# Performance work log

Measured on AMD Instinct MI355X. Metric: run time of the kernel, lower is better.

Reference implementation:

```python
import jax, jax.numpy as jnp
from jax import lax

D_MODEL = 1024
BATCH = 2
SEQ = 16384
DEPTH = 1

R_HEADS = 8
R_HEAD_DIM = 64
R_WIDTH = R_HEADS * R_HEAD_DIM
DECAY_LORA = 64
ICLR_LORA = 64
GATE_LORA = 160
LNX_EPS = 64e-5
R_COLS = 3 * R_WIDTH + DECAY_LORA + ICLR_LORA + GATE_LORA
N_Q_HEADS = 8
N_KV_HEADS = 2
GQA = N_Q_HEADS // N_KV_HEADS
HEAD_DIM = 64
N_WIDTH = N_Q_HEADS * HEAD_DIM
KV_WIDTH = N_KV_HEADS * HEAD_DIM
N_COLS = N_WIDTH + 6 * KV_WIDTH + 3 * N_Q_HEADS
CMP_BLOCK = 32
CMP_STRIDE = 16
CMP_HIDDEN = 256
SEL_BLOCK = 64
SEL_TOPK = 16
WINDOW = 512
Q_BLOCK = 128
ROPE_THETA = 500000.0
ROT_DIM = HEAD_DIM // 4
IN_COLS = R_COLS + N_COLS
MIX_WIDTH = R_WIDTH + N_WIDTH
D_FF = ((8 * D_MODEL + 3 * 256 - 1) // (3 * 256)) * 256
NORM_EPS = 1e-6
MASK = -1e30
FORCE = 1e6


def rms_norm(x, g):
    xf = x.astype(jnp.float32)
    y = xf * lax.rsqrt(jnp.mean(xf * xf, axis=-1, keepdims=True) + NORM_EPS)
    return (y * g.astype(jnp.float32)).astype(x.dtype)


def partial_rope(x, pos):
    half = ROT_DIM // 2
    inv_freq = jnp.power(jnp.float32(ROPE_THETA), -jnp.arange(half, dtype=jnp.float32) * 2.0 / ROT_DIM)
    ang = pos.astype(jnp.float32)[..., None] * inv_freq
    cos = jnp.cos(ang)[:, :, None, :]
    sin = jnp.sin(ang)[:, :, None, :]
    xf = x.astype(jnp.float32)
    x1 = xf[..., :half]
    x2 = xf[..., half:ROT_DIM]
    out = jnp.concatenate([x1 * cos - x2 * sin, x2 * cos + x1 * sin, xf[..., ROT_DIM:]], axis=-1)
    return out.astype(x.dtype)


def rwkv7_group(cols, mu_shift, w0, w2, a0, a2, g2, k_k, k_a, r_k, lnx_w, lnx_b):
    B, S, _ = cols.shape
    f32 = jnp.float32
    prev = jnp.pad(cols, ((0, 0), (1, 0), (0, 0)))[:, :-1]
    cols = cols + (prev - cols) * mu_shift
    o = 0
    r = cols[..., o:o + R_WIDTH]; o += R_WIDTH
    k = cols[..., o:o + R_WIDTH]; o += R_WIDTH
    v = cols[..., o:o + R_WIDTH]; o += R_WIDTH
    w_lat = cols[..., o:o + DECAY_LORA]; o += DECAY_LORA
    a_lat = cols[..., o:o + ICLR_LORA]; o += ICLR_LORA
    g_lat = cols[..., o:o + GATE_LORA]

    w = -jax.nn.softplus(-(w0 + jnp.tanh(w_lat) @ w2).astype(f32)) - 0.5
    decay = jnp.exp(-jnp.exp(w))
    a = jax.nn.sigmoid((a0 + a_lat @ a2).astype(f32))
    g = jax.nn.sigmoid(g_lat) @ g2
    kk = (k * k_k).astype(f32)
    k_mod = k.astype(f32) * (1.0 + (a - 1.0) * k_a.astype(f32))

    heads = lambda t: t.astype(f32).reshape(B, S, R_HEADS, R_HEAD_DIM)
    kk = heads(kk)
    kk = kk / jnp.maximum(jnp.sqrt(jnp.sum(kk * kk, axis=-1, keepdims=True)), 1e-12)
    rh, kh, vh, ah, wh = heads(r), heads(k_mod), heads(v), heads(a), heads(decay)

    def step(state, inp):
        r_t, w_t, k_t, v_t, an_t, b_t = inp
        sa = jnp.einsum('bhvk,bhk->bhv', state, an_t)
        state = state * w_t[:, :, None, :] + sa[..., None] * b_t[:, :, None, :] + v_t[..., None] * k_t[:, :, None, :]
        return state, jnp.einsum('bhvk,bhk->bhv', state, r_t)

    seq_first = lambda t: jnp.moveaxis(t, 1, 0)
    state0 = jnp.zeros((B, R_HEADS, R_HEAD_DIM, R_HEAD_DIM), f32)
    xs = (seq_first(rh), seq_first(wh), seq_first(kh), seq_first(vh), seq_first(-kk), seq_first(kk * ah))
    _, y = lax.scan(step, state0, xs)
    y = jnp.moveaxis(y, 0, 1)

    mean = jnp.mean(y, axis=-1, keepdims=True)
    var = jnp.mean(jnp.square(y - mean), axis=-1, keepdims=True)
    y = ((y - mean) * lax.rsqrt(var + LNX_EPS)).reshape(B, S, R_WIDTH) * lnx_w + lnx_b
    bonus = jnp.sum(rh * kh * r_k.astype(f32), axis=-1, keepdims=True) * vh
    y = (y + bonus.reshape(B, S, R_WIDTH)) * g
    return y.astype(cols.dtype)


def compress(t, pe, w1, b1, w2):
    B, Hk, S, D = t.shape
    n_blk = S // CMP_STRIDE
    n_sub = CMP_BLOCK // CMP_STRIDE
    n_cmp = n_blk - n_sub + 1
    blocks = t.reshape(B, Hk, n_blk, CMP_STRIDE, D)
    win = jnp.concatenate([blocks[:, :, i:i + n_cmp] for i in range(n_sub)], axis=3)
    win = (win + pe).reshape(B, Hk, n_cmp, CMP_BLOCK * D)
    return jax.nn.silu(win @ w1 + b1) @ w2


def nsa_group(cols, positions, pe_k, wk1, bk1, wk2, pe_v, wv1, bv1, wv2):
    B, S, _ = cols.shape
    f32 = jnp.float32
    scale = HEAD_DIM ** -0.5
    q = partial_rope(cols[..., :N_WIDTH].reshape(B, S, N_Q_HEADS, HEAD_DIM), positions)
    q = q.reshape(B, S, N_KV_HEADS, GQA, HEAD_DIM).transpose(0, 2, 3, 1, 4)

    def kv(i, rope):
        o = N_WIDTH + i * KV_WIDTH
        t = cols[..., o:o + KV_WIDTH].reshape(B, S, N_KV_HEADS, HEAD_DIM)
        if rope:
            t = partial_rope(t, positions)
        return t.transpose(0, 2, 1, 3)

    k_cmp, v_cmp = kv(0, False), kv(1, False)
    k_slc, v_slc = kv(2, True), kv(3, True)
    k_win, v_win = kv(4, True), kv(5, True)
    gates = jax.nn.sigmoid(cols[..., N_WIDTH + 6 * KV_WIDTH:].reshape(B, S, N_KV_HEADS, GQA, 3))
    gates = gates.transpose(0, 2, 3, 1, 4)

    kc = compress(k_cmp, pe_k, wk1, bk1, wk2)
    vc = compress(v_cmp, pe_v, wv1, bv1, wv2)
    n_cmp = kc.shape[2]
    pos_c = positions[:, CMP_BLOCK - 1::CMP_STRIDE][:, :n_cmp]
    kc = partial_rope(kc.transpose(0, 2, 1, 3), pos_c).transpose(0, 2, 1, 3)
    cmp_end = jnp.arange(n_cmp) * CMP_STRIDE + CMP_BLOCK - 1

    n_sel = S // SEL_BLOCK
    n_top = min(SEL_TOPK, n_sel)
    ks_blocks = k_slc.reshape(B, N_KV_HEADS, n_sel, SEL_BLOCK, HEAD_DIM)
    vs_blocks = v_slc.reshape(B, N_KV_HEADS, n_sel, SEL_BLOCK, HEAD_DIM)
    c_start = jnp.arange(n_cmp)[:, None] * CMP_STRIDE
    s_start = jnp.arange(n_sel)[None, :] * SEL_BLOCK
    cover = ((c_start < s_start + SEL_BLOCK) & (c_start + CMP_BLOCK > s_start)).astype(f32)
    sel_ids = jnp.arange(n_sel)
    bidx = jnp.arange(B)[:, None, None, None]
    hidx = jnp.arange(N_KV_HEADS)[None, :, None, None]

    kw_pad = jnp.pad(k_win, ((0, 0), (0, 0), (WINDOW, 0), (0, 0)))
    vw_pad = jnp.pad(v_win, ((0, 0), (0, 0), (WINDOW, 0), (0, 0)))

    def q_block(qb):
        start = qb * Q_BLOCK
        t = start + jnp.arange(Q_BLOCK)
        qq = lax.dynamic_slice_in_dim(q, start, Q_BLOCK, axis=3)
        gg = lax.dynamic_slice_in_dim(gates, start, Q_BLOCK, axis=3)

        s = jnp.einsum('bkgqd,bknd->bkgqn', qq, kc).astype(f32) * scale
        valid = cmp_end[None, :] <= t[:, None]
        p = jax.nn.softmax(jnp.where(valid, s, MASK), axis=-1)
        p = jnp.where(valid, p, 0.0)
        o_cmp = jnp.einsum('bkgqn,bknd->bkgqd', p.astype(vc.dtype), vc)

        imp = jnp.sum(p, axis=2) @ cover
        cur = t // SEL_BLOCK
        forced = (sel_ids[None] == 0) | (sel_ids[None] == cur[:, None]) | (sel_ids[None] == cur[:, None] - 1)
        score = jnp.where(forced, FORCE, jnp.where(sel_ids[None] <= cur[:, None], imp, MASK))
        _, idx = lax.top_k(score, n_top)
        k_sel = ks_blocks[bidx, hidx, idx]
        v_sel = vs_blocks[bidx, hidx, idx]
        tok = idx[..., None] * SEL_BLOCK + jnp.arange(SEL_BLOCK)
        valid = (tok <= t[:, None, None])[:, :, None]
        s = jnp.einsum('bkgqd,bkqjld->bkgqjl', qq, k_sel).astype(f32) * scale
        s = jnp.where(valid, s, MASK).reshape(B, N_KV_HEADS, GQA, Q_BLOCK, n_top * SEL_BLOCK)
        p = jax.nn.softmax(s, axis=-1).reshape(B, N_KV_HEADS, GQA, Q_BLOCK, n_top, SEL_BLOCK)
        o_sel = jnp.einsum('bkgqjl,bkqjld->bkgqd', p.astype(v_sel.dtype), v_sel)

        kw = lax.dynamic_slice_in_dim(kw_pad, start, WINDOW + Q_BLOCK, axis=2)
        vw = lax.dynamic_slice_in_dim(vw_pad, start, WINDOW + Q_BLOCK, axis=2)
        kpos = start - WINDOW + jnp.arange(WINDOW + Q_BLOCK)
        valid = (kpos[None] <= t[:, None]) & (kpos[None] > t[:, None] - WINDOW) & (kpos[None] >= 0)
        s = jnp.einsum('bkgqd,bksd->bkgqs', qq, kw).astype(f32) * scale
        p = jax.nn.softmax(jnp.where(valid, s, MASK), axis=-1)
        o_win = jnp.einsum('bkgqs,bksd->bkgqd', p.astype(vw.dtype), vw)

        o = gg[..., 0:1] * o_cmp + gg[..., 1:2] * o_sel + gg[..., 2:3] * o_win
        return o.astype(cols.dtype)

    out = lax.map(q_block, jnp.arange(S // Q_BLOCK))
    out = jnp.moveaxis(out, 0, 3).reshape(B, N_KV_HEADS, GQA, S, HEAD_DIM)
    return out.transpose(0, 3, 1, 2, 4).reshape(B, S, N_WIDTH)


def swiglu(x, w_gate, w_up, w_down):
    return (jax.nn.silu(x @ w_gate) * (x @ w_up)) @ w_down


def setup_inputs(seed: int = 0) -> dict:
    key = jax.random.key(seed)
    ks = iter(jax.random.split(key, 40))
    f32 = jnp.float32
    L = DEPTH
    nrm = lambda shape, s: jax.random.normal(next(ks), shape, f32) * s
    uni = lambda shape, lo, hi: jax.random.uniform(next(ks), shape, f32, lo, hi)
    x = nrm((BATCH, SEQ, D_MODEL), 1.0)
    positions = (jax.random.randint(next(ks), (BATCH, 1), 0, 4096, jnp.int32)
                 + jnp.arange(SEQ, dtype=jnp.int32)[None, :])
    return {
        "x": x,
        "positions": positions,
        "norm_mix": 1.0 + nrm((L, D_MODEL), 0.02),
        "w_in": nrm((L, D_MODEL, IN_COLS), D_MODEL ** -0.5),
        "mu_shift": uni((L, R_COLS), 0.0, 1.0),
        "w0": uni((L, R_WIDTH), -6.0, -1.0),
        "w2": nrm((L, DECAY_LORA, R_WIDTH), 0.1),
        "a0": nrm((L, R_WIDTH), 0.1),
        "a2": nrm((L, ICLR_LORA, R_WIDTH), 0.1),
        "g2": nrm((L, GATE_LORA, R_WIDTH), GATE_LORA ** -0.5),
        "k_k": 0.85 + nrm((L, R_WIDTH), 0.05),
        "k_a": 1.0 + nrm((L, R_WIDTH), 0.05),
        "r_k": nrm((L, R_HEADS, R_HEAD_DIM), 0.1),
        "lnx_w": 1.0 + nrm((L, R_WIDTH), 0.02),
        "lnx_b": nrm((L, R_WIDTH), 0.01),
        "pe_k": nrm((L, CMP_BLOCK, HEAD_DIM), 0.1),
        "wk1": nrm((L, CMP_BLOCK * HEAD_DIM, CMP_HIDDEN), (CMP_BLOCK * HEAD_DIM) ** -0.5),
        "bk1": nrm((L, CMP_HIDDEN), 0.01),
        "wk2": nrm((L, CMP_HIDDEN, HEAD_DIM), CMP_HIDDEN ** -0.5),
        "pe_v": nrm((L, CMP_BLOCK, HEAD_DIM), 0.1),
        "wv1": nrm((L, CMP_BLOCK * HEAD_DIM, CMP_HIDDEN), (CMP_BLOCK * HEAD_DIM) ** -0.5),
        "bv1": nrm((L, CMP_HIDDEN), 0.01),
        "wv2": nrm((L, CMP_HIDDEN, HEAD_DIM), CMP_HIDDEN ** -0.5),
        "w_out": nrm((L, MIX_WIDTH, D_MODEL), MIX_WIDTH ** -0.5),
        "norm_ffn": 1.0 + nrm((L, D_MODEL), 0.02),
        "w_gate": nrm((L, D_MODEL, D_FF), D_MODEL ** -0.5),
        "w_up": nrm((L, D_MODEL, D_FF), D_MODEL ** -0.5),
        "w_down": nrm((L, D_FF, D_MODEL), D_FF ** -0.5),
        "norm_final": 1.0 + nrm((D_MODEL,), 0.02),
    }

# ... rest of the reference not shown
```

## Files before the change

### kernel.hip

```cpp
#include <hip/hip_runtime.h>
#include <hip/hip_cooperative_groups.h>
#include <cstdio>
namespace cg = cooperative_groups;

#ifndef MK_SINGLE
#define MK_SINGLE 1
#endif

#define DI __device__ __forceinline__
typedef unsigned short bf16_t;
typedef short bf16x8 __attribute__((ext_vector_type(8)));
typedef float f32x16 __attribute__((ext_vector_type(16)));
typedef __bf16 bf2_t __attribute__((ext_vector_type(2)));
typedef float f2_t __attribute__((ext_vector_type(2)));

constexpr int T_ = 32768, S_ = 16384;
constexpr int PLD = 3200;
constexpr int QC = 1856, KVC = 2368, GC = 3136;
constexpr int DFF = 2816;
constexpr int NTHR = 256;
constexpr float QSC = 0.125f * 1.4426950408889634f;

#define MFMA32(a, b, c) __builtin_amdgcn_mfma_f32_32x32x16_bf16((a), (b), (c), 0, 0, 0)

// ... 11 lines not shown
#pragma unroll
    for (int o = 32; o; o >>= 1) v += __shfl_xor(v, o);
    return v;
}
DI float sigmoidf_(float x) { return 1.f / (1.f + __expf(-x)); }
DI int crow(int reg, int h) { return (reg & 3) + 8 * (reg >> 2) + 4 * h; }

struct P {
    const float* x; const int* pos; const float *norm_mix, *w_in, *mu, *w0, *w2, *a0, *a2, *g2, *k_k, *k_a, *r_k, *lnx_w, *lnx_b,
        *pe_k, *wk1, *bk1, *wk2, *pe_v, *wv1, *bv1, *wv2, *w_out, *norm_ffn, *w_gate, *w_up, *w_down, *norm_final;
    float* out;
    bf16_t *WinT, *WoutT, *WguT, *WdnT, *w2T, *a2T, *g2T, *w1T, *wc2T;
    float *b1p, *cosT, *sinT;
    unsigned* counter; unsigned* bar;
    bf16_t *A, *proj, *stream;
    bf16_t* gbuf; float* yraw; bf16_t *vT, *hid, *kc, *vcT;
};

DI float tr_val(const P& p, int job, int k, int n) {
    switch (job) {
    case 0: { int c = n < 1824 ? n : ((n >= 1856 && n < 3160) ? n - 32 : -1); return c >= 0 ? p.w_in[(size_t)k * 3128 + c] : 0.f; }
    case 1: return p.w_out[k * 1024 + n];
    case 2: { int q = n >> 6, r = n & 63; return r < 32 ? p.w_gate[(size_t)k * DFF + q * 32 + r] : p.w_up[(size_t)k * DFF + q * 32 + r - 32]; }
    case 3: return p.w_down[(size_t)k * 1024 + n];
    case 4: return p.w2[k * 512 + n];
    case 5: return p.a2[k * 512 + n];
    case 6: return p.g2[k * 512 + n];
    case 7: return p.wk1[k * 256 + n];
    case 8: return p.wv1[k * 256 + n];
    case 9: return n < 64 ? p.wk2[k * 64 + n] : 0.f;
    default: return n < 64 ? p.wv2[k * 64 + n] : 0.f;
// ... 64 lines not shown
    const int row = idx * 4 + (tidx() >> 6), lane = tidx() & 63;
    const float4* sp = (const float4*)(src + (size_t)row * 1024);
    float4 v[4]; float ss = 0.f;
#pragma unroll
    for (int i = 0; i < 4; ++i) { v[i] = sp[lane + 64 * i]; ss += v[i].x * v[i].x + v[i].y * v[i].y + v[i].z * v[i].z + v[i].w * v[i].w; }
    ss = wave_sum(ss);
    const float rs = rsqrtf(ss * (1.f / 1024.f) + 1e-6f);
#pragma unroll
    for (int i = 0; i < 4; ++i) {
        const float4 gv = ((const float4*)g)[lane + 64 * i];
        uint2 o; o.x = pack2(v[i].x * rs * gv.x, v[i].y * rs * gv.y); o.y = pack2(v[i].z * rs * gv.z, v[i].w * rs * gv.w);
        *(uint2*)(dst + (size_t)row * 1024 + (lane + 64 * i) * 4) = o;
    }
}
DI void phase0(const P& p, char* smem) {
    if (blockIdx.x == 0 && tidx() == 0) *p.counter = 0u;
    constexpr int NTR = 3480, NB1 = 32, NCS = 1024, NXN = 8192;
    for (int it = blockIdx.x; it < NTR + NB1 + NCS + NXN; it += gridDim.x) {
        if (it < NTR) tr_item(p, it, (float*)smem);
        else if (it < NTR + NB1) b1_item(p, it - NTR);
        else if (it < NTR + NB1 + NCS) cs_item(p, it - NTR - NB1);
        else rms_item(p.x, p.norm_mix, p.A, it - NTR - NB1 - NCS);
    }
}

struct AFPlain { const bf16_t* A; int lda; DI uint4 load(int row, int k) const { return *(const uint4*)(A + (size_t)row * lda + k); } };
struct AFCmp {
    const bf16_t* base;
    DI uint4 load(int r, int k) const { int tok = 16 * r + (k >> 6); tok = tok < S_ ? tok : S_ - 1; return *(const uint4*)(base + (size_t)tok * PLD + (k & 63)); }
};

// ... 273 lines not shown
        const float inv = 1.f / fmaxf(sqrtf(ss), 1e-12f);
#pragma unroll
        for (int e = 0; e < 8; ++e) { kk[e] *= inv; bb[e] = kk[e] * av[e]; }
        bf16_t* sp = p.stream + ((size_t)((b * 8 + h) * S_ + s) * 6) * 64 + cgp * 8;
        *(uint4*)(sp) = pack8(om); *(uint4*)(sp + 64) = pack8(km); *(uint4*)(sp + 128) = pack8(kk);
        *(uint4*)(sp + 192) = pack8(bb); *(uint4*)(sp + 256) = pack8(r); *(uint4*)(sp + 320) = pack8(v);
        *(uint4*)(p.gbuf + (size_t)gi * 512 + cb) = pack8(gg);
    }
    __syncthreads();
    }
}

DI void rope_item(const P& p, int idx, char* smem) {
    const int tt0 = idx * 64, tid = tidx();
    bf16_t* vtile = (bf16_t*)smem;
    __syncthreads();
#pragma unroll 1
    for (int it = 0; it < 2; ++it) {
        const int item = tid + it * 256, tok = item >> 3, head = item & 7, gi = tt0 + tok;
        bf16_t* ptr = p.proj + (size_t)gi * PLD + QC + head * 64;
        const float4 c0 = *(const float4*)(p.cosT + (size_t)gi * 8), c1 = *(const float4*)(p.cosT + (size_t)gi * 8 + 4);
        const float4 s0 = *(const float4*)(p.sinT + (size_t)gi * 8), s1 = *(const float4*)(p.sinT + (size_t)gi * 8 + 4);
        const float cc[8] = {c0.x, c0.y, c0.z, c0.w, c1.x, c1.y, c1.z, c1.w}, sn[8] = {s0.x, s0.y, s0.z, s0.w, s1.x, s1.y, s1.z, s1.w};
        float a[8], b[8];
        unpack8(*(const uint4*)ptr, a); unpack8(*(const uint4*)(ptr + 8), b);
#pragma unroll
        for (int e = 0; e < 8; ++e) { const float x1 = a[e], x2 = b[e]; a[e] = (x1 * cc[e] - x2 * sn[e]) * QSC; b[e] = (x2 * cc[e] + x1 * sn[e]) * QSC; }
        *(uint4*)ptr = pack8(a); *(uint4*)(ptr + 8) = pack8(b);
#pragma unroll
        for (int q = 2; q < 8; ++q) {
// ... 2 lines not shown
            for (int e = 0; e < 8; ++e) a[e] *= QSC;
            *(uint4*)(ptr + q * 8) = pack8(a);
        }
    }
    {
        const int tok = tid >> 2, sel = (tid >> 1) & 1, hk = tid & 1, gi = tt0 + tok;
        const float4 c0 = *(const float4*)(p.cosT + (size_t)gi * 8), c1 = *(const float4*)(p.cosT + (size_t)gi * 8 + 4);
        const float4 s0 = *(const float4*)(p.sinT + (size_t)gi * 8), s1 = *(const float4*)(p.sinT + (size_t)gi * 8 + 4);
        const float cc[8] = {c0.x, c0.y, c0.z, c0.w, c1.x, c1.y, c1.z, c1.w}, sn[8] = {s0.x, s0.y, s0.z, s0.w, s1.x, s1.y, s1.z, s1.w};
        float a[8], b[8];
        {
            bf16_t* ptr = p.proj + (size_t)gi * PLD + KVC + (sel ? 4 : 2) * 128 + hk * 64;
            unpack8(*(const uint4*)ptr, a); unpack8(*(const uint4*)(ptr + 8), b);
#pragma unroll
            for (int e = 0; e < 8; ++e) { const float x1 = a[e], x2 = b[e]; a[e] = x1 * cc[e] - x2 * sn[e]; b[e] = x2 * cc[e] + x1 * sn[e]; }
            *(uint4*)ptr = pack8(a); *(uint4*)(ptr + 8) = pack8(b);
        }
        {
            const bf16_t* ptr = p.proj + (size_t)gi * PLD + KVC + (sel ? 5 : 3) * 128 + hk * 64;
            bf16_t* vt = vtile + (size_t)((sel * 2 + hk) * 64) * 72 + tok;
            unpack8(*(const uint4*)ptr, a); unpack8(*(const uint4*)(ptr + 8), b);
#pragma unroll
            for (int e = 0; e < 8; ++e) { const float x1 = a[e], x2 = b[e]; a[e] = x1 * cc[e] - x2 * sn[e]; b[e] = x2 * cc[e] + x1 * sn[e]; }
#pragma unroll
            for (int e = 0; e < 8; ++e) { vt[e * 72] = f2bf(a[e]); vt[(8 + e) * 72] = f2bf(b[e]); }
#pragma unroll
            for (int q = 2; q < 8; ++q) {
                const uint4 u = *(const uint4*)(ptr + q * 8);
                const unsigned w[4] = {u.x, u.y, u.z, u.w};
#pragma unroll
                for (int e = 0; e < 4; ++e) { vt[(q * 8 + 2 * e) * 72] = (bf16_t)(w[e] & 0xffffu); vt[(q * 8 + 2 * e + 1) * 72] = (bf16_t)(w[e] >> 16); }
            }
        }
    }
    __syncthreads();
    const int b = tt0 >> 14, s0 = tt0 & (S_ - 1);
#pragma unroll
    for (int i = 0; i < 8; ++i) {
        const int c = tid + i * 256, grp = c >> 9, d = (c >> 3) & 63, ch = c & 7, sel = grp >> 1, hk = grp & 1;
        const uint4 u = *(const uint4*)&vtile[(size_t)(grp * 64 + d) * 72 + ch * 8];
        *(uint4*)(p.vT + ((size_t)((sel * 4 + b * 2 + hk) * 64 + d)) * S_ + s0 + ch * 8) = u;
    }
}

DI void phase2(const P& p, char* smem) {
    for (int it = blockIdx.x; it < 128 + 512 + 1024; it += gridDim.x) {
        if (it < 128) {
            const int kv = it >> 6, bhk = (it >> 4) & 3, mt = (it >> 1) & 7, nt = it & 1, b = bhk >> 1, hk = bhk & 1;
            AFCmp af{p.proj + (size_t)(b * S_) * PLD + KVC + kv * 128 + hk * 64};
            EpiHid ep{p.hid + (size_t)((kv * 4 + bhk) * 1024) * 256, p.b1p + kv * 256};
            gemm_tile<1>(af, p.w1T + (size_t)(kv * 256 + nt * 128) * 2048, 2048, mt * 128, nt * 128, ep, smem);
        } else if (it < 640) rope_item(p, it - 128, smem);
        else rwkv_prep(p, it - 640, smem);
    }
}
DI void phase3(const P& p, char* smem) {
    for (int it = blockIdx.x; it < 64; it += gridDim.x) {
        const int kv = it >> 5, bhk = (it >> 3) & 3, mt = it & 7, b = bhk >> 1;
        AFPlain af{p.hid + (size_t)((kv * 4 + bhk) * 1024) * 256, 256};
        if (kv == 0) { EpiKc ep{p.kc + (size_t)bhk * 1024 * 64, p.cosT, p.sinT, b * S_}; gemm_tile<1>(af, p.wc2T, 256, mt * 128, 0, ep, smem); }
        else { EpiVc ep{p.vcT + (size_t)bhk * 64 * 1024, smem}; gemm_tile<1>(af, p.wc2T + 128 * 256, 256, mt * 128, 0, ep, smem); }
    }
}

template <int CTRL> DI float dpp_add(float x) { return x + __int_as_float(__builtin_amdgcn_mov_dpp(__float_as_int(x), CTRL, 0xF, 0xF, true)); }
DI float red16(float x) { x = dpp_add<0xB1>(x); x = dpp_add<0x4E>(x); x = dpp_add<0x141>(x); x = dpp_add<0x140>(x); return x; }

DI void cvt_store(const uint4 u, const bool isom, float* d) {
    float f0 = bflo(u.x), f1 = bfhi(u.x), f2 = bflo(u.y), f3 = bfhi(u.y), f4 = bflo(u.z), f5 = bfhi(u.z), f6 = bflo(u.w), f7 = bfhi(u.w);
    if (isom) { f0 = 1.f - f0; f1 = 1.f - f1; f2 = 1.f - f2; f3 = 1.f - f3; f4 = 1.f - f4; f5 = 1.f - f5; f6 = 1.f - f6; f7 = 1.f - f7; }
    *(float4*)d = make_float4(f0, f1, f2, f3); *(float4*)(d + 4) = make_float4(f4, f5, f6, f7);
}
DI void scan_unit(const P& p, int su, char* smem) {
    const int xcd = su & 7, kq = su >> 3, bh = xcd * 2 + (kq >> 3), oct = kq & 7, b = bh >> 3, h = bh & 7;
    const int tid = tidx(), wave = tid >> 6, lane = tid & 63;
    float* buf = (float*)smem;
    float* ypb = (float*)(smem + 49152);
// ... 213 lines not shown
        PIPE_WAIT(B)
        PIPE_STORES(B)
        __syncthreads();
        const int jnnn = jnn >= 0 ? next(jnn) : -1;
        PIPE_LOADS(B, (jnnn >= 0 ? jnnn : jn))
        comp(jn);
        if (jnn < 0) break;
        j = jnn; jn = jnnn;
    }
    asm volatile("s_waitcnt vmcnt(0)" : "+v"(Ak0), "+v"(Ak1), "+v"(Av0), "+v"(Av1), "+v"(Bk0), "+v"(Bk1), "+v"(Bv0), "+v"(Bv1));
#undef PIPE_LOADS
#undef PIPE_WAIT
#undef PIPE_STORES
}

DI void attn_unit(const P& p, int u, char* smem) {
    AttnSmem& sm = *(AttnSmem*)smem;
    const int tid = tidx(), wave = tid >> 6, lane = tid & 63, rr = lane & 31, hh = lane >> 5;
    const int tile = 511 - (u >> 2), bhk = u & 3, b = bhk >> 1, hk = bhk & 1, t0 = tile * 32;
    const int tokl = wave * 8 + (rr >> 2), t = t0 + tokl, g = rr & 3, head = hk * 4 + g;
    const size_t tokg = (size_t)b * S_ + t;
    uint4* qs = &sm.q[wave * 256 + lane];
#pragma unroll
    for (int ks = 0; ks < 4; ++ks) qs[ks * 64] = *(const uint4*)(p.proj + tokg * PLD + QC + head * 64 + ks * 16 + hh * 8);
#define GATE(i) sigmoidf_(__uint_as_float((unsigned)p.proj[((size_t)b * S_ + t) * PLD + GC + head * 3 + (i)] << 16))
#pragma unroll
    for (int i = 0; i < 8; ++i) *(float4*)&sm.imp[(tid + i * 256) * 4] = make_float4(0.f, 0.f, 0.f, 0.f);
    sm.selbits[tid] = 0u;
    f32x16 o[2];
#pragma unroll
// ... 64 lines not shown
    }
    __syncthreads();
    if (tid < 8) sm.bunion[tid] = sm.wunion[tid] | sm.wunion[8 + tid] | sm.wunion[16 + tid] | sm.wunion[24 + tid];
    __syncthreads();
    {
        const float g0 = GATE(0);
#pragma unroll
        for (int dt = 0; dt < 2; ++dt)
#pragma unroll
            for (int i = 0; i < 16; ++i) { park[(dt * 16 + i) * 64] = g0 * o[dt][i]; o[dt][i] = 0.f; }
    }
    {
        const bf16_t* kb = p.proj + (size_t)(b * S_) * PLD + KVC + 2 * 128 + hk * 64;
        const bf16_t* vb = p.vT + (size_t)((0 * 4 + bhk) * 64) * S_;
        m = -1e30f; l = 0.f;
        auto nextj = [&](int j) -> int {
            ++j;
            while (j <= cur) {
                const unsigned w = sm.bunion[j >> 5] >> (j & 31);
                if (w) { j += __ffs((int)w) - 1; return j <= cur ? j : -1; }
                j = (j | 31) + 1;
            }
            return -1;
        };
        attn_pipe<true>(sm, tid, nextj(-1), nextj, [&](int j) -> const bf16_t* { return kb + (size_t)j * 64 * PLD; }, PLD,
                        [&](int j) -> const bf16_t* { return vb + j * 64; }, S_, [&](int j) {
            if ((sm.wunion[wave * 8 + (j >> 5)] >> (j & 31)) & 1u) {
                const bool selme = (sm.selbits[tokl * 8 + (j >> 5)] >> (j & 31)) & 1u;
                if (j < cur) attn_tile<1, false>(sm, qs, o, m, l, 0.f, 0, 0, selme, lane, tokl, 0);
                else attn_tile<1, true>(sm, qs, o, m, l, 0.f, 0, selme ? t - j * 64 : -1, true, lane, tokl, 0);
            }
        });
        const float lt = l + __shfl_xor(l, 32);
        const float sc = lt > 0.f ? GATE(1) / lt : 0.f;
#pragma unroll
        for (int dt = 0; dt < 2; ++dt)
#pragma unroll
            for (int i = 0; i < 16; ++i) { park[(dt * 16 + i) * 64] += sc * o[dt][i]; o[dt][i] = 0.f; }
    }
    {
        const bf16_t* kb = p.proj + (size_t)(b * S_) * PLD + KVC + 4 * 128 + hk * 64;
        const bf16_t* vb = p.vT + (size_t)((1 * 4 + bhk) * 64) * S_;
        m = -1e30f; l = 0.f;
        const int jlo = (t0 >= 511) ? ((t0 - 511) >> 6) : 0, jhi = t0 >> 6;
        attn_pipe<true>(sm, tid, jlo, [&](int j) -> int { return j + 1 <= jhi ? j + 1 : -1; }, [&](int j) -> const bf16_t* { return kb + (size_t)j * 64 * PLD; }, PLD,
                        [&](int j) -> const bf16_t* { return vb + j * 64; }, S_, [&](int j) {
            if (j * 64 >= twmin + 7 - 511 && j * 64 + 63 <= twmin) attn_tile<1, false>(sm, qs, o, m, l, 0.f, 0, 0, true, lane, tokl, 0);
// ... 150 lines not shown

#define XB_TMO      128
#define XB_XCNT(j)  (256  + 64 * (j))
#define XB_XSUB(j)  (1280 + 64 * (j))
#define XB_XGEN(j)  (2304 + 64 * (j))
#define XB_TOP      3328
#define XB_TOPGEN   3392
#define XCD_BAR_WORDS 3456
#define XB_SPIN_CAP (1u << 22)
#define LAS __attribute__((address_space(3)))
DI unsigned xb_ld(unsigned* p) { return __hip_atomic_load(p, __ATOMIC_RELAXED, __HIP_MEMORY_SCOPE_AGENT); }
DI unsigned xb_add(unsigned* p, unsigned v) { return __hip_atomic_fetch_add(p, v, __ATOMIC_RELAXED, __HIP_MEMORY_SCOPE_AGENT); }
DI unsigned xb_xcc_id() { return (unsigned)__builtin_amdgcn_s_getreg((3 << 11) | 20) & 0xFu; }
#define XB_SPIN(cond, bar) do { unsigned _sp = 0; while (cond) { __builtin_amdgcn_s_sleep(1); \
    if ((++_sp & 255u) == 0u) { if (xb_ld(&(bar)[XB_TMO])) break; if (_sp > XB_SPIN_CAP) { atomicAdd(&(bar)[XB_TMO], 1u); break; } } } } while (0)
struct XcdBarrier { unsigned* bar; unsigned x; volatile LAS unsigned* st; };
DI XcdBarrier xcd_barrier_post(unsigned* bar, volatile LAS unsigned* st) {
    XcdBarrier b; b.bar = bar; b.x = xb_xcc_id(); b.st = st;
    if (tidx() == 0) (void)xb_add(&bar[XB_XCNT(b.x)], 1u);
    return b;
}
DI void xcd_barrier_complete(unsigned* bar, unsigned x, unsigned& nloc, unsigned& nx) {
    const unsigned G = gridDim.x * gridDim.y * gridDim.z;
    unsigned sum, cnt, mine, sp = 0u;
    for (;;) {
        sum = 0u; cnt = 0u; mine = 0u;
#pragma unroll
        for (unsigned j = 0; j < 16; ++j) { const unsigned c = xb_ld(&bar[XB_XCNT(j)]); sum += c; cnt += (c > 0u) ? 1u : 0u; mine = (j == x) ? c : mine; }
        if (sum == G) break;
        __builtin_amdgcn_s_sleep(1);
        if ((++sp & 255u) == 0u) { if (xb_ld(&bar[XB_TMO])) break; if (sp > XB_SPIN_CAP) { atomicAdd(&bar[XB_TMO], 1u); break; } }
    }
    nloc = mine > 0u ? mine : 1u; nx = cnt > 0u ? cnt : 1u;
}
DI void xcd_barrier(const XcdBarrier& b) {
    asm volatile("s_waitcnt vmcnt(0)" ::: "memory");
    __syncthreads();
    if (tidx() == 0) {
        unsigned* bar = b.bar;
        __builtin_amdgcn_s_waitcnt(0);
        unsigned nloc = b.st[0], nx = b.st[1];
        if (nloc == 0u) { xcd_barrier_complete(bar, b.x, nloc, nx); b.st[0] = nloc; b.st[1] = nx; }
        const unsigned old = xb_add(&bar[XB_XSUB(b.x)], 1u);
        const unsigned gen = old / nloc;
        if (old + 1u == (gen + 1u) * nloc) {
            __builtin_amdgcn_fence(__ATOMIC_RELEASE, "agent");
            asm volatile("s_waitcnt vmcnt(0)" ::: "memory");
            const unsigned og = xb_add(&bar[XB_TOP], 1u);
            const unsigned tg = og / nx;
            if (og + 1u == (tg + 1u) * nx) xb_add(&bar[XB_TOPGEN], 1u);
            else XB_SPIN(xb_ld(&bar[XB_TOPGEN]) == tg, bar);
            __builtin_amdgcn_fence(__ATOMIC_ACQUIRE, "agent");
            xb_add(&bar[XB_XGEN(b.x)], 1u);
            asm volatile("s_waitcnt vmcnt(0)" ::: "memory");
        } else {
            XB_SPIN(xb_ld(&bar[XB_XGEN(b.x)]) == gen, bar);
            __builtin_amdgcn_fence(__ATOMIC_ACQUIRE, "agent");
            asm volatile("s_waitcnt vmcnt(0)" ::: "memory");
        }
    }
    __syncthreads();
}

__global__ void __launch_bounds__(NTHR, 2) mega_kernel(P p) {
    __shared__ __attribute__((aligned(16))) char smem[SMEM_BYTES];
    __shared__ uint4 xb_words;
    cg::grid_group grid = cg::this_grid();
    if (p.x == nullptr) grid.sync();
    if (tidx() == 0) xb_words = make_uint4(0u, 0u, 0u, 0u);
    __syncthreads();
    const XcdBarrier xb = xcd_barrier_post(p.bar, (volatile LAS unsigned*)&xb_words);
    run_phase(p, 0, smem); xcd_barrier(xb);
    run_phase(p, 1, smem); xcd_barrier(xb);
    run_phase(p, 2, smem); xcd_barrier(xb);
    run_phase(p, 3, smem); xcd_barrier(xb);
    run_phase(p, 4, smem); xcd_barrier(xb);
    run_phase(p, 5, smem); xcd_barrier(xb);
    run_phase(p, 6, smem); xcd_barrier(xb);
    run_phase(p, 7, smem); xcd_barrier(xb);
    run_phase(p, 8, smem); xcd_barrier(xb);
    run_phase(p, 9, smem); xcd_barrier(xb);
    run_phase(p, 10, smem);
}
__global__ void __launch_bounds__(NTHR, 2) phase_kernel(P p, int ph) {
    __shared__ __attribute__((aligned(16))) char smem[SMEM_BYTES];
    run_phase(p, ph, smem);
}

extern "C" void kernel_launch(void* const* d_in, const int* in_sizes, int n_in, void* d_out, int out_size, void* d_ws, size_t ws_size,
                              hipStream_t stream) {
    P p{};
// ... 10 lines not shown
    size_t off = 0;
    auto take = [&](size_t bytes) { char* r = ws + off; off += (bytes + 255) & ~(size_t)255; return r; };
    p.WinT = (bf16_t*)take((size_t)3200 * 1024 * 2);
    p.WoutT = (bf16_t*)take((size_t)1024 * 1024 * 2);
    p.WguT = (bf16_t*)take((size_t)5632 * 1024 * 2);
    p.WdnT = (bf16_t*)take((size_t)1024 * DFF * 2);
    p.w2T = (bf16_t*)take(512 * 64 * 2);
    p.a2T = (bf16_t*)take(512 * 64 * 2);
    p.g2T = (bf16_t*)take(512 * 160 * 2);
    p.w1T = (bf16_t*)take((size_t)2 * 256 * 2048 * 2);
    p.wc2T = (bf16_t*)take(2 * 128 * 256 * 2);
    p.b1p = (float*)take(512 * 4);
    p.cosT = (float*)take((size_t)T_ * 8 * 4);
    p.sinT = (float*)take((size_t)T_ * 8 * 4);
    p.counter = (unsigned*)take(256);
    p.bar = (unsigned*)take(XCD_BAR_WORDS * 4);
    off = (size_t)32 << 20;
    p.A = (bf16_t*)take((size_t)T_ * 1024 * 2);
    p.proj = (bf16_t*)take((size_t)T_ * PLD * 2);
    p.stream = (bf16_t*)take((size_t)T_ * 8 * 384 * 2);
    if (off > ws_size) fprintf(stderr, "workspace too small: need %zu have %zu\n", off, ws_size);
    char* ob = (char*)d_out;
    p.gbuf = (bf16_t*)ob;
    p.yraw = (float*)(ob + ((size_t)32 << 20));
    p.vT = (bf16_t*)(ob + ((size_t)96 << 20));
    p.hid = (bf16_t*)(ob + ((size_t)112 << 20));
    p.kc = (bf16_t*)(ob + ((size_t)116 << 20));
    p.vcT = (bf16_t*)(ob + ((size_t)116 << 20) + (512 << 10));
#if MK_SINGLE
    static int grid_blocks = 0;
    if (!grid_blocks) {
        int dev = 0, cus = 0, per_cu = 0;
        hipGetDevice(&dev);
        hipDeviceGetAttribute(&cus, hipDeviceAttributeMultiprocessorCount, dev);
        hipOccupancyMaxActiveBlocksPerMultiprocessor(&per_cu, mega_kernel, NTHR, 0);
        if (per_cu > 2) per_cu = 2;
        if (per_cu < 1) per_cu = 1;
        grid_blocks = cus * per_cu;
    }
    (void)hipMemsetAsync(p.bar, 0, XCD_BAR_WORDS * 4, stream);
    void* args[] = {&p};
    hipError_t e = hipLaunchCooperativeKernel((void*)mega_kernel, dim3(grid_blocks), dim3(NTHR), args, 0, stream);
    if (e != hipSuccess) fprintf(stderr, "cooperative launch failed: %s (grid %d)\n", hipGetErrorString(e), grid_blocks);
#else
    for (int ph = 0; ph < NPHASE; ++ph) phase_kernel<<<512, NTHR, 0, stream>>>(p, ph);
#endif
}
```

Measured before the change: 3.292 ms.

## Overlap RWKV scan with NSA projection stages and pre-swizzle selection K/V for MFMA

Restructures the phases of the mega kernel. When the grid has 512 blocks, 128 blocks run the RWKV scan while the other 384 compute the NSA projection columns, the rope step and the compression MLPs, synchronised by a second sub-grid barrier. A flag releases the scan blocks into the dynamic attention work queue. Rope also writes K and V for the selection branch into MFMA-fragment-swizzled buffers, and the selection attention becomes a register double-buffered global-load pipeline in place of the shared-memory tile path. This adds workspace, a second barrier, and a spin-wait whose timeout could break correctness.

Result: no change. 3.231 ms (-1.9%).

```diff
diff --git a/kernel.hip b/kernel.hip
--- a/kernel.hip
+++ b/kernel.hip
@@ -49,7 +49,7 @@
     float *b1p, *cosT, *sinT;
     unsigned* counter; unsigned* bar;
     bf16_t *A, *proj, *stream;
-    bf16_t* gbuf; float* yraw; bf16_t *vT, *hid, *kc, *vcT;
+    bf16_t* gbuf; float* yraw; bf16_t *vT, *hid, *kc, *vcT, *ksw, *vsw;
 };
 
 DI float tr_val(const P& p, int job, int k, int n) {
@@ -144,7 +144,7 @@
     }
 }
 DI void phase0(const P& p, char* smem) {
-    if (blockIdx.x == 0 && tidx() == 0) *p.counter = 0u;
+    if (blockIdx.x == 0 && tidx() < 8) p.counter[tidx()] = 0u;
     constexpr int NTR = 3480, NB1 = 32, NCS = 1024, NXN = 8192;
     for (int it = blockIdx.x; it < NTR + NB1 + NCS + NXN; it += gridDim.x) {
         if (it < NTR) tr_item(p, it, (float*)smem);
@@ -448,6 +448,7 @@
 DI void rope_item(const P& p, int idx, char* smem) {
     const int tt0 = idx * 64, tid = tidx();
     bf16_t* vtile = (bf16_t*)smem;
+    bf16_t* ktile = vtile + 4 * 64 * 72;
     __syncthreads();
 #pragma unroll 1
     for (int it = 0; it < 2; ++it) {
@@ -480,7 +481,14 @@
             unpack8(*(const uint4*)ptr, a); unpack8(*(const uint4*)(ptr + 8), b);
 #pragma unroll
             for (int e = 0; e < 8; ++e) { const float x1 = a[e], x2 = b[e]; a[e] = x1 * cc[e] - x2 * sn[e]; b[e] = x2 * cc[e] + x1 * sn[e]; }
-            *(uint4*)ptr = pack8(a); *(uint4*)(ptr + 8) = pack8(b);
+            const uint4 ra_ = pack8(a), rb_ = pack8(b);
+            *(uint4*)ptr = ra_; *(uint4*)(ptr + 8) = rb_;
+            if (sel == 0) {
+                bf16_t* kt = ktile + (size_t)(hk * 64 + tok) * 72;
+                *(uint4*)kt = ra_; *(uint4*)(kt + 8) = rb_;
+#pragma unroll
+                for (int q = 2; q < 8; ++q) *(uint4*)(kt + q * 8) = *(const uint4*)(ptr + q * 8);
+            }
         }
         {
             const bf16_t* ptr = p.proj + (size_t)gi * PLD + KVC + (sel ? 5 : 3) * 128 + hk * 64;
@@ -507,26 +515,45 @@
         const uint4 u = *(const uint4*)&vtile[(size_t)(grp * 64 + d) * 72 + ch * 8];
         *(uint4*)(p.vT + ((size_t)((sel * 4 + b * 2 + hk) * 64 + d)) * S_ + s0 + ch * 8) = u;
     }
-}
-
+    const int blk = s0 >> 6;
+#pragma unroll
+    for (int i = 0; i < 4; ++i) {
+        const int c = tid + i * 256, hk = c >> 9, g8 = (c >> 6) & 7, ln = c & 63, rr = ln & 31, hh = ln >> 5;
+        const size_t dsto = ((size_t)(((b * 2 + hk) * 256 + blk) * 8 + g8) * 64 + ln) * 8;
+        {
+            const int mt = g8 >> 2, ks = g8 & 3;
+            *(uint4*)(p.ksw + dsto) = *(const uint4*)&ktile[(size_t)(hk * 64 + mt * 32 + rr) * 72 + ks * 16 + hh * 8];
+        }
+        {
+            const int mt = g8 >> 2, s2 = (g8 >> 1) & 1, dt = g8 & 1;
+            const bf16_t* row = &vtile[(size_t)((0 * 2 + hk) * 64 + dt * 32 + rr) * 72 + mt * 32 + 16 * s2 + 4 * hh];
+            const uint2 lo = *(const uint2*)row, hi = *(const uint2*)(row + 8);
+            *(uint4*)(p.vsw + dsto) = make_uint4(lo.x, lo.y, hi.x, hi.y);
+        }
+    }
+}
+
+DI void cmp1_item(const P& p, const int it, char* smem) {
+    const int kv = it >> 6, bhk = (it >> 4) & 3, mt = (it >> 1) & 7, nt = it & 1, b = bhk >> 1, hk = bhk & 1;
+    AFCmp af{p.proj + (size_t)(b * S_) * PLD + KVC + kv * 128 + hk * 64};
+    EpiHid ep{p.hid + (size_t)((kv * 4 + bhk) * 1024) * 256, p.b1p + kv * 256};
+    gemm_tile<1>(af, p.w1T + (size_t)(kv * 256 + nt * 128) * 2048, 2048, mt * 128, nt * 128, ep, smem);
+}
+DI void cmp2_item(const P& p, const int it, char* smem) {
+    const int kv = it >> 5, bhk = (it >> 3) & 3, mt = it & 7, b = bhk >> 1;
+    AFPlain af{p.hid + (size_t)((kv * 4 + bhk) * 1024) * 256, 256};
+    if (kv == 0) { EpiKc ep{p.kc + (size_t)bhk * 1024 * 64, p.cosT, p.sinT, b * S_}; gemm_tile<1>(af, p.wc2T, 256, mt * 128, 0, ep, smem); }
+    else { EpiVc ep{p.vcT + (size_t)bhk * 64 * 1024, smem}; gemm_tile<1>(af, p.wc2T + 128 * 256, 256, mt * 128, 0, ep, smem); }
+}
 DI void phase2(const P& p, char* smem) {
     for (int it = blockIdx.x; it < 128 + 512 + 1024; it += gridDim.x) {
-        if (it < 128) {
-            const int kv = it >> 6, bhk = (it >> 4) & 3, mt = (it >> 1) & 7, nt = it & 1, b = bhk >> 1, hk = bhk & 1;
-            AFCmp af{p.proj + (size_t)(b * S_) * PLD + KVC + kv * 128 + hk * 64};
-            EpiHid ep{p.hid + (size_t)((kv * 4 + bhk) * 1024) * 256, p.b1p + kv * 256};
-            gemm_tile<1>(af, p.w1T + (size_t)(kv * 256 + nt * 128) * 2048, 2048, mt * 128, nt * 128, ep, smem);
-        } else if (it < 640) rope_item(p, it - 128, smem);
+        if (it < 128) cmp1_item(p, it, smem);
+        else if (it < 640) rope_item(p, it - 128, smem);
         else rwkv_prep(p, it - 640, smem);
     }
 }
 DI void phase3(const P& p, char* smem) {
-    for (int it = blockIdx.x; it < 64; it += gridDim.x) {
-        const int kv = it >> 5, bhk = (it >> 3) & 3, mt = it & 7, b = bhk >> 1;
-        AFPlain af{p.hid + (size_t)((kv * 4 + bhk) * 1024) * 256, 256};
-        if (kv == 0) { EpiKc ep{p.kc + (size_t)bhk * 1024 * 64, p.cosT, p.sinT, b * S_}; gemm_tile<1>(af, p.wc2T, 256, mt * 128, 0, ep, smem); }
-        else { EpiVc ep{p.vcT + (size_t)bhk * 64 * 1024, smem}; gemm_tile<1>(af, p.wc2T + 128 * 256, 256, mt * 128, 0, ep, smem); }
-    }
+    for (int it = blockIdx.x; it < 64; it += gridDim.x) cmp2_item(p, it, smem);
 }
 
 template <int CTRL> DI float dpp_add(float x) { return x + __int_as_float(__builtin_amdgcn_mov_dpp(__float_as_int(x), CTRL, 0xF, 0xF, true)); }
@@ -770,6 +797,55 @@
 #undef PIPE_STORES
 }
 
+
+template <bool EM>
+DI void sel_scores(const u32x4 k0, const u32x4 k1, const u32x4 k2, const u32x4 k3, const u32x4 k4, const u32x4 k5, const u32x4 k6, const u32x4 k7,
+                   const uint4* qs, float& l, const int lo, const int hi, const bool lane_on, const int lane,
+                   u32x4& pf0, u32x4& pf1, u32x4& pf2, u32x4& pf3) {
+    const int hh = lane >> 5;
+    f32x16 s0, s1;
+#pragma unroll
+    for (int i = 0; i < 16; ++i) { s0[i] = 0.f; s1[i] = 0.f; }
+    {
+        const bf16x8 q0 = __builtin_bit_cast(bf16x8, qs[0]), q1 = __builtin_bit_cast(bf16x8, qs[64]), q2 = __builtin_bit_cast(bf16x8, qs[128]), q3 = __builtin_bit_cast(bf16x8, qs[192]);
+        s0 = MFMA32(__builtin_bit_cast(bf16x8, k0), q0, s0); s1 = MFMA32(__builtin_bit_cast(bf16x8, k4), q0, s1);
+        s0 = MFMA32(__builtin_bit_cast(bf16x8, k1), q1, s0); s1 = MFMA32(__builtin_bit_cast(bf16x8, k5), q1, s1);
+        s0 = MFMA32(__builtin_bit_cast(bf16x8, k2), q2, s0); s1 = MFMA32(__builtin_bit_cast(bf16x8, k6), q2, s1);
+        s0 = MFMA32(__builtin_bit_cast(bf16x8, k3), q3, s0); s1 = MFMA32(__builtin_bit_cast(bf16x8, k7), q3, s1);
+    }
+    float psum = 0.f;
+    if (EM) {
+        const int lo2 = lo - 4 * hh, hi2 = hi - 4 * hh;
+#pragma unroll
+        for (int i = 0; i < 16; ++i) {
+            const int kc_ = (i & 3) + 8 * (i >> 2);
+            float v = (kc_ >= lo2 && kc_ <= hi2) ? s0[i] : -1e30f;
+            float w = (kc_ + 32 >= lo2 && kc_ + 32 <= hi2) ? s1[i] : -1e30f;
+            v = __builtin_amdgcn_exp2f(v); w = __builtin_amdgcn_exp2f(w);
+            s0[i] = v; s1[i] = w; psum += v + w;
+        }
+    } else {
+        const float off = lane_on ? 0.f : -1e30f;
+#pragma unroll
+        for (int i = 0; i < 16; ++i) {
+            const float v = __builtin_amdgcn_exp2f(s0[i] + off), w = __builtin_amdgcn_exp2f(s1[i] + off);
+            s0[i] = v; s1[i] = w; psum += v + w;
+        }
+    }
+    l += psum;
+    pf0.x = pack2(s0[0], s0[1]); pf0.y = pack2(s0[2], s0[3]); pf0.z = pack2(s0[4], s0[5]); pf0.w = pack2(s0[6], s0[7]);
+    pf1.x = pack2(s0[8], s0[9]); pf1.y = pack2(s0[10], s0[11]); pf1.z = pack2(s0[12], s0[13]); pf1.w = pack2(s0[14], s0[15]);
+    pf2.x = pack2(s1[0], s1[1]); pf2.y = pack2(s1[2], s1[3]); pf2.z = pack2(s1[4], s1[5]); pf2.w = pack2(s1[6], s1[7]);
+    pf3.x = pack2(s1[8], s1[9]); pf3.y = pack2(s1[10], s1[11]); pf3.z = pack2(s1[12], s1[13]); pf3.w = pack2(s1[14], s1[15]);
+}
+DI void sel_pv(const u32x4 v0, const u32x4 v1, const u32x4 v2, const u32x4 v3, const u32x4 v4, const u32x4 v5, const u32x4 v6, const u32x4 v7,
+               const u32x4 pf0, const u32x4 pf1, const u32x4 pf2, const u32x4 pf3, f32x16 (&o)[2]) {
+    o[0] = MFMA32(__builtin_bit_cast(bf16x8, v0), __builtin_bit_cast(bf16x8, pf0), o[0]); o[1] = MFMA32(__builtin_bit_cast(bf16x8, v1), __builtin_bit_cast(bf16x8, pf0), o[1]);
+    o[0] = MFMA32(__builtin_bit_cast(bf16x8, v2), __builtin_bit_cast(bf16x8, pf1), o[0]); o[1] = MFMA32(__builtin_bit_cast(bf16x8, v3), __builtin_bit_cast(bf16x8, pf1), o[1]);
+    o[0] = MFMA32(__builtin_bit_cast(bf16x8, v4), __builtin_bit_cast(bf16x8, pf2), o[0]); o[1] = MFMA32(__builtin_bit_cast(bf16x8, v5), __builtin_bit_cast(bf16x8, pf2), o[1]);
+    o[0] = MFMA32(__builtin_bit_cast(bf16x8, v6), __builtin_bit_cast(bf16x8, pf3), o[0]); o[1] = MFMA32(__builtin_bit_cast(bf16x8, v7), __builtin_bit_cast(bf16x8, pf3), o[1]);
+}
+
 DI void attn_unit(const P& p, int u, char* smem) {
     AttnSmem& sm = *(AttnSmem*)smem;
     const int tid = tidx(), wave = tid >> 6, lane = tid & 63, rr = lane & 31, hh = lane >> 5;
@@ -864,23 +940,52 @@
         const bf16_t* kb = p.proj + (size_t)(b * S_) * PLD + KVC + 2 * 128 + hk * 64;
         const bf16_t* vb = p.vT + (size_t)((0 * 4 + bhk) * 64) * S_;
         m = -1e30f; l = 0.f;
-        auto nextj = [&](int j) -> int {
+        (void)kb; (void)vb;
+        auto nextw = [&](int j) -> int {
             ++j;
             while (j <= cur) {
-                const unsigned w = sm.bunion[j >> 5] >> (j & 31);
+                const unsigned w = sm.wunion[wave * 8 + (j >> 5)] >> (j & 31);
                 if (w) { j += __ffs((int)w) - 1; return j <= cur ? j : -1; }
                 j = (j | 31) + 1;
             }
             return -1;
         };
-        attn_pipe<true>(sm, tid, nextj(-1), nextj, [&](int j) -> const bf16_t* { return kb + (size_t)j * 64 * PLD; }, PLD,
-                        [&](int j) -> const bf16_t* { return vb + j * 64; }, S_, [&](int j) {
-            if ((sm.wunion[wave * 8 + (j >> 5)] >> (j & 31)) & 1u) {
-                const bool selme = (sm.selbits[tokl * 8 + (j >> 5)] >> (j & 31)) & 1u;
-                if (j < cur) attn_tile<1, false>(sm, qs, o, m, l, 0.f, 0, 0, selme, lane, tokl, 0);
-                else attn_tile<1, true>(sm, qs, o, m, l, 0.f, 0, selme ? t - j * 64 : -1, true, lane, tokl, 0);
-            }
-        });
+        const bf16_t* kswb = p.ksw + ((size_t)bhk * 256 * 512 + lane) * 8;
+        const bf16_t* vswb = p.vsw + ((size_t)bhk * 256 * 512 + lane) * 8;
+        u32x4 A0, A1, A2, A3, A4, A5, A6, A7, B0, B1, B2, B3, B4, B5, B6, B7, V0, V1, V2, V3, V4, V5, V6, V7, pf0, pf1, pf2, pf3;
+#define SEL_LD8(R, BASE, JJ) { const bf16_t* b_ = (BASE) + (size_t)(JJ) * 4096; GLD16(R##0, b_); GLD16(R##1, b_ + 512); GLD16(R##2, b_ + 1024); GLD16(R##3, b_ + 1536); \
+        GLD16(R##4, b_ + 2048); GLD16(R##5, b_ + 2560); GLD16(R##6, b_ + 3072); GLD16(R##7, b_ + 3584); }
+#define SEL_WAIT8(R, N) asm volatile("s_waitcnt vmcnt(" #N ")" : "+v"(R##0), "+v"(R##1), "+v"(R##2), "+v"(R##3), "+v"(R##4), "+v"(R##5), "+v"(R##6), "+v"(R##7))
+#define SEL_TILE(K, JJ) { \
+        const int jj_ = (JJ); \
+        const bool selme_ = (sm.selbits[tokl * 8 + (jj_ >> 5)] >> (jj_ & 31)) & 1u; \
+        SEL_WAIT8(K, 16); \
+        if (jj_ < cur) sel_scores<false>(K##0, K##1, K##2, K##3, K##4, K##5, K##6, K##7, qs, l, 0, 0, selme_, lane, pf0, pf1, pf2, pf3); \
+        else sel_scores<true>(K##0, K##1, K##2, K##3, K##4, K##5, K##6, K##7, qs, l, 0, selme_ ? t - jj_ * 64 : -1, true, lane, pf0, pf1, pf2, pf3); \
+        SEL_WAIT8(V, 8); \
+        sel_pv(V0, V1, V2, V3, V4, V5, V6, V7, pf0, pf1, pf2, pf3, o); }
+        int j = nextw(-1);
+        if (j >= 0) {
+            SEL_LD8(A, kswb, j)
+            while (true) {
+                const int jn = nextw(j);
+                SEL_LD8(V, vswb, j)
+                SEL_LD8(B, kswb, (jn >= 0 ? jn : j))
+                SEL_TILE(A, j)
+                if (jn < 0) break;
+                const int jnn = nextw(jn);
+                SEL_LD8(V, vswb, jn)
+                SEL_LD8(A, kswb, (jnn >= 0 ? jnn : jn))
+                SEL_TILE(B, jn)
+                if (jnn < 0) break;
+                j = jnn;
+            }
+            asm volatile("s_waitcnt vmcnt(0)" : "+v"(A0), "+v"(A1), "+v"(A2), "+v"(A3), "+v"(A4), "+v"(A5), "+v"(A6), "+v"(A7), "+v"(B0), "+v"(B1), "+v"(B2), "+v"(B3), "+v"(B4), "+v"(B5), "+v"(B6), "+v"(B7));
+            asm volatile("s_waitcnt vmcnt(0)" : "+v"(V0), "+v"(V1), "+v"(V2), "+v"(V3), "+v"(V4), "+v"(V5), "+v"(V6), "+v"(V7));
+        }
+#undef SEL_LD8
+#undef SEL_WAIT8
+#undef SEL_TILE
         const float lt = l + __shfl_xor(l, 32);
         const float sc = lt > 0.f ? GATE(1) / lt : 0.f;
 #pragma unroll
@@ -1061,14 +1166,13 @@
 DI unsigned xb_xcc_id() { return (unsigned)__builtin_amdgcn_s_getreg((3 << 11) | 20) & 0xFu; }
 #define XB_SPIN(cond, bar) do { unsigned _sp = 0; while (cond) { __builtin_amdgcn_s_sleep(1); \
     if ((++_sp & 255u) == 0u) { if (xb_ld(&(bar)[XB_TMO])) break; if (_sp > XB_SPIN_CAP) { atomicAdd(&(bar)[XB_TMO], 1u); break; } } } } while (0)
-struct XcdBarrier { unsigned* bar; unsigned x; volatile LAS unsigned* st; };
-DI XcdBarrier xcd_barrier_post(unsigned* bar, volatile LAS unsigned* st) {
-    XcdBarrier b; b.bar = bar; b.x = xb_xcc_id(); b.st = st;
+struct XcdBarrier { unsigned* bar; unsigned x; volatile LAS unsigned* st; unsigned G; };
+DI XcdBarrier xcd_barrier_post(unsigned* bar, volatile LAS unsigned* st, const unsigned G) {
+    XcdBarrier b; b.bar = bar; b.x = xb_xcc_id(); b.st = st; b.G = G;
     if (tidx() == 0) (void)xb_add(&bar[XB_XCNT(b.x)], 1u);
     return b;
 }
-DI void xcd_barrier_complete(unsigned* bar, unsigned x, unsigned& nloc, unsigned& nx) {
-    const unsigned G = gridDim.x * gridDim.y * gridDim.z;
+DI void xcd_barrier_complete(unsigned* bar, unsigned x, unsigned& nloc, unsigned& nx, const unsigned G) {
     unsigned sum, cnt, mine, sp = 0u;
     for (;;) {
         sum = 0u; cnt = 0u; mine = 0u;
@@ -1087,7 +1191,7 @@
         unsigned* bar = b.bar;
         __builtin_amdgcn_s_waitcnt(0);
         unsigned nloc = b.st[0], nx = b.st[1];
-        if (nloc == 0u) { xcd_barrier_complete(bar, b.x, nloc, nx); b.st[0] = nloc; b.st[1] = nx; }
+        if (nloc == 0u) { xcd_barrier_complete(bar, b.x, nloc, nx, b.G); b.st[0] = nloc; b.st[1] = nx; }
         const unsigned old = xb_add(&bar[XB_XSUB(b.x)], 1u);
         const unsigned gen = old / nloc;
         if (old + 1u == (gen + 1u) * nloc) {
@@ -1109,19 +1213,69 @@
     __syncthreads();
 }
 
+DI void phase4_fused(const P& p, char* smem, const XcdBarrier& xb2) {
+    const int tid = tidx();
+    if (blockIdx.x < 128) {
+        scan_unit(p, blockIdx.x, smem);
+        if (tid == 0) {
+            unsigned sp = 0u;
+            while (xb_ld(p.counter + 4) == 0u) { __builtin_amdgcn_s_sleep(8); if (++sp > (1u << 22)) break; }
+            __builtin_amdgcn_fence(__ATOMIC_ACQUIRE, "agent");
+            asm volatile("s_waitcnt vmcnt(0)" ::: "memory");
+        }
+        __syncthreads();
+    } else {
+        const int lb = blockIdx.x - 128;
+        for (int it = lb; it < 2560; it += 384) {
+            const int mt = it / 10, nt = 15 + (it - mt * 10);
+            gemm_tile<8>(AFPlain{p.A, 1024}, p.WinT + (size_t)nt * 128 * 1024, 1024, mt * 128, nt * 128, EpiProj{p.proj}, smem);
+        }
+        xcd_barrier(xb2);
+        for (int it = lb; it < 640; it += 384) { if (it < 128) cmp1_item(p, it, smem); else rope_item(p, it - 128, smem); }
+        xcd_barrier(xb2);
+        for (int it = lb; it < 64; it += 384) cmp2_item(p, it, smem);
+        xcd_barrier(xb2);
+        if (lb == 0 && tid == 0) __hip_atomic_store(p.counter + 4, 1u, __ATOMIC_RELEASE, __HIP_MEMORY_SCOPE_AGENT);
+    }
+    AttnSmem& sm = *(AttnSmem*)smem;
+    while (true) {
+        __syncthreads();
+        if (tidx() == 0) sm.unit = (int)atomicAdd(p.counter, 1u);
+        __syncthreads();
+        const int u = sm.unit;
+        if (u >= 2048) break;
+        attn_unit(p, u, smem);
+    }
+}
+
 __global__ void __launch_bounds__(NTHR, 2) mega_kernel(P p) {
     __shared__ __attribute__((aligned(16))) char smem[SMEM_BYTES];
     __shared__ uint4 xb_words;
+    __shared__ uint4 xb_words2;
     cg::grid_group grid = cg::this_grid();
     if (p.x == nullptr) grid.sync();
-    if (tidx() == 0) xb_words = make_uint4(0u, 0u, 0u, 0u);
-    __syncthreads();
-    const XcdBarrier xb = xcd_barrier_post(p.bar, (volatile LAS unsigned*)&xb_words);
+    if (tidx() == 0) { xb_words = make_uint4(0u, 0u, 0u, 0u); xb_words2 = make_uint4(0u, 0u, 0u, 0u); }
+    __syncthreads();
+    const XcdBarrier xb = xcd_barrier_post(p.bar, (volatile LAS unsigned*)&xb_words, gridDim.x);
     run_phase(p, 0, smem); xcd_barrier(xb);
-    run_phase(p, 1, smem); xcd_barrier(xb);
-    run_phase(p, 2, smem); xcd_barrier(xb);
-    run_phase(p, 3, smem); xcd_barrier(xb);
-    run_phase(p, 4, smem); xcd_barrier(xb);
+    if (gridDim.x == 512) {
+        XcdBarrier xb2; xb2.bar = p.bar + XCD_BAR_WORDS; xb2.x = xb.x; xb2.st = (volatile LAS unsigned*)&xb_words2; xb2.G = 384u;
+        if (blockIdx.x >= 128 && tidx() == 0) (void)xb_add(&xb2.bar[XB_XCNT(xb2.x)], 1u);
+        for (int rd = 0;; ++rd) {
+            int mt, nt; if (!gemm_order(rd, 15, mt, nt)) break;
+            gemm_tile<8>(AFPlain{p.A, 1024}, p.WinT + (size_t)nt * 128 * 1024, 1024, mt * 128, nt * 128, EpiProj{p.proj}, smem);
+        }
+        xcd_barrier(xb);
+        for (int it = blockIdx.x; it < 1024; it += gridDim.x) rwkv_prep(p, it, smem);
+        xcd_barrier(xb);
+        phase4_fused(p, smem, xb2);
+        xcd_barrier(xb);
+    } else {
+        run_phase(p, 1, smem); xcd_barrier(xb);
+        run_phase(p, 2, smem); xcd_barrier(xb);
+        run_phase(p, 3, smem); xcd_barrier(xb);
+        run_phase(p, 4, smem); xcd_barrier(xb);
+    }
     run_phase(p, 5, smem); xcd_barrier(xb);
     run_phase(p, 6, smem); xcd_barrier(xb);
     run_phase(p, 7, smem); xcd_barrier(xb);
@@ -1162,11 +1316,13 @@
     p.cosT = (float*)take((size_t)T_ * 8 * 4);
     p.sinT = (float*)take((size_t)T_ * 8 * 4);
     p.counter = (unsigned*)take(256);
-    p.bar = (unsigned*)take(XCD_BAR_WORDS * 4);
+    p.bar = (unsigned*)take(2 * XCD_BAR_WORDS * 4);
     off = (size_t)32 << 20;
     p.A = (bf16_t*)take((size_t)T_ * 1024 * 2);
     p.proj = (bf16_t*)take((size_t)T_ * PLD * 2);
     p.stream = (bf16_t*)take((size_t)T_ * 8 * 384 * 2);
+    p.ksw = (bf16_t*)take((size_t)4 * 256 * 4096 * 2);
+    p.vsw = (bf16_t*)take((size_t)4 * 256 * 4096 * 2);
     if (off > ws_size) fprintf(stderr, "workspace too small: need %zu have %zu\n", off, ws_size);
     char* ob = (char*)d_out;
     p.gbuf = (bf16_t*)ob;
@@ -1186,7 +1342,7 @@
         if (per_cu < 1) per_cu = 1;
         grid_blocks = cus * per_cu;
     }
-    (void)hipMemsetAsync(p.bar, 0, XCD_BAR_WORDS * 4, stream);
+    (void)hipMemsetAsync(p.bar, 0, 2 * XCD_BAR_WORDS * 4, stream);
     void* args[] = {&p};
     hipError_t e = hipLaunchCooperativeKernel((void*)mega_kernel, dim3(grid_blocks), dim3(NTHR), args, 0, stream);
     if (e != hipSuccess) fprintf(stderr, "cooperative launch failed: %s (grid %d)\n", hipGetErrorString(e), grid_blocks);
```
